# Kernel tuning notes

Measured on AMD Instinct MI355X. Metric: run time of the kernel, lower is better.

## Reference

```python
import math
import jax, jax.numpy as jnp
from jax import lax

D_MODEL = 1024
BATCH = 16
SEQ = 2048
DEPTH = 2

NSA_HEADS = 8
NSA_KV_HEADS = 2
NSA_GROUP = NSA_HEADS // NSA_KV_HEADS
NSA_HEAD_DIM = 64
NSA_BRANCHES = 3
CMP_BLOCK = 32
CMP_STRIDE = 16
CMP_HIDDEN = 128
SEL_BLOCK = 64
SEL_TOPN = 8
WINDOW = 512
NSA_Q_BLOCK = 64
FORCE_BONUS = 1000.0
GLA_HEADS = 4
GLA_DK = 64
GLA_DV = 128
GLA_GATE_RANK = 16
GLA_TAU = 16.0
GLA_CHUNK = 64
MLA_HEADS = 16
MLA_NOPE = 64
MLA_ROPE = 32
MLA_V = 64
MLA_Q_LORA = 384
MLA_KV_LORA = 256
ROPE_THETA = 10000.0
ATTN_Q_BLOCK = 128
NORM_EPS = 1e-5
NEG_INF = -1e30
DEEPNORM_ALPHA = (2 * DEPTH) ** 0.25
DEEPNORM_BETA = (8 * DEPTH) ** -0.25
N_EVEN = (DEPTH + 1) // 2
N_ODD = DEPTH // 2

NSA_Q_W = NSA_HEADS * NSA_HEAD_DIM
NSA_KV_W = NSA_BRANCHES * 2 * NSA_KV_HEADS * NSA_HEAD_DIM
NSA_GATE_W = NSA_BRANCHES * NSA_HEADS
GLA_QK_W = GLA_HEADS * GLA_DK
GLA_V_W = GLA_HEADS * GLA_DV
EVEN_SPLITS = (NSA_Q_W, NSA_KV_W, NSA_GATE_W, NSA_Q_W, GLA_QK_W, GLA_QK_W, GLA_V_W, GLA_GATE_RANK, GLA_V_W)
EVEN_IN_W = 3368
EVEN_OUT_W = NSA_Q_W + GLA_V_W
MLA_Z_W = MLA_HEADS * MLA_V
ODD_SPLITS = (MLA_Q_LORA, MLA_KV_LORA, MLA_ROPE, MLA_Z_W)
ODD_IN_W = 1696


def _split(h, sizes):
    out, off = [], 0
    for s in sizes:
        out.append(h[..., off:off + s])
        off += s
    return out


def _layernorm(x, g, b):
    xf = x.astype(jnp.float32)
    mu = jnp.mean(xf, -1, keepdims=True)
    var = jnp.mean(jnp.square(xf - mu), -1, keepdims=True)
    return ((xf - mu) * lax.rsqrt(var + NORM_EPS) * g + b).astype(x.dtype)


def _rmsnorm(x, g):
    xf = x.astype(jnp.float32)
    y = xf * lax.rsqrt(jnp.mean(jnp.square(xf), -1, keepdims=True) + NORM_EPS)
    return (y * g).astype(x.dtype)


def _alibi_slopes(n):
    return jnp.exp2(-(8.0 / n) * jnp.arange(1, n + 1, dtype=jnp.float32))


def _masked_softmax(s, mask):
    p = jax.nn.softmax(jnp.where(mask, s, NEG_INF), axis=-1)
    return p * mask


def _rope(x, pos):
    d = x.shape[-1]
    half = d // 2
    freqs = jnp.exp(-math.log(ROPE_THETA) * jnp.arange(half, dtype=jnp.float32) * 2.0 / d)
    ang = pos[:, None] * freqs[None, :]
    shape = (ang.shape[0],) + (1,) * (x.ndim - 3) + (half,)
    cos = jnp.cos(ang).reshape(shape).astype(x.dtype)
    sin = jnp.sin(ang).reshape(shape).astype(x.dtype)
    x1, x2 = x[..., :half], x[..., half:]
    return jnp.concatenate([x1 * cos - x2 * sin, x2 * cos + x1 * sin], -1)


def nsa_mixer(q, kv, gate_logits, cmp_pe, cmp_w1, cmp_w2):
    in_dtype = q.dtype
    B, S, _ = q.shape
    G, R, dh = NSA_KV_HEADS, NSA_GROUP, NSA_HEAD_DIM
    q = (q * dh ** -0.5).reshape(B, S, G, R, dh).transpose(0, 2, 3, 1, 4)
    kv = kv.reshape(B, S, NSA_BRANCHES, 2, G, dh).transpose(2, 3, 0, 4, 1, 5)
    slopes = _alibi_slopes(NSA_HEADS).reshape(G, R)[:, :, None, None]
    pos = jnp.arange(S)

    n_cmp = (S - CMP_BLOCK) // CMP_STRIDE + 1
    cmp_start = jnp.arange(n_cmp) * CMP_STRIDE
    cmp_idx = cmp_start[:, None] + jnp.arange(CMP_BLOCK)[None, :]

    def compress(t, j):
        blk = t[:, :, cmp_idx] + cmp_pe[j]
        h = jax.nn.silu(blk.reshape(B, G, n_cmp, CMP_BLOCK * dh) @ cmp_w1[j])
        return h @ cmp_w2[j]

    k_cmp = compress(kv[0, 0], 0)
    v_cmp = compress(kv[0, 1], 1)
    cmp_end = cmp_start + CMP_BLOCK - 1
    dist_c = (pos[:, None] - cmp_end[None, :]).astype(jnp.float32)
    s = jnp.einsum('bgrtd,bgnd->bgrtn', q, k_cmp).astype(jnp.float32) - slopes * dist_c
    p_cmp = _masked_softmax(s, dist_c >= 0)
    o_cmp = jnp.einsum('bgrtn,bgnd->bgrtd', p_cmp.astype(v_cmp.dtype), v_cmp)

    n_sel = S // SEL_BLOCK
    n_top = min(SEL_TOPN, n_sel)
    sel_start = jnp.arange(n_sel) * SEL_BLOCK
    overlap = jnp.clip(
        jnp.minimum(cmp_start[:, None] + CMP_BLOCK, sel_start[None, :] + SEL_BLOCK)
        - jnp.maximum(cmp_start[:, None], sel_start[None, :]), 0).astype(jnp.float32) / CMP_BLOCK
    imp = jnp.einsum('bgrtn,nj->bgtj', p_cmp, overlap)
    cur = (pos // SEL_BLOCK)[:, None]
    jj = jnp.arange(n_sel)[None, :]
    forced = (jj == 0) | (jj == cur) | (jj == cur - 1)
    imp = jnp.where(jj > cur, -1.0, imp + jnp.where(forced, FORCE_BONUS, 0.0))
    _, sel_idx = lax.top_k(imp, n_top)

    k_sel = kv[1, 0].reshape(B, G, n_sel, SEL_BLOCK, dh)
    v_sel = kv[1, 1].reshape(B, G, n_sel, SEL_BLOCK, dh)
    pad = ((0, 0), (0, 0), (WINDOW, 0), (0, 0))
    k_win = jnp.pad(kv[2, 0], pad)
    v_win = jnp.pad(kv[2, 1], pad)

    qb_len = NSA_Q_BLOCK
    n_qb = S // qb_len
    q_blocks = q.reshape(B, G, R, n_qb, qb_len, dh).transpose(3, 0, 1, 2, 4, 5)
    idx_blocks = sel_idx.reshape(B, G, n_qb, qb_len, n_top).transpose(2, 0, 1, 3, 4)
    starts = jnp.arange(n_qb) * qb_len
    bi = jnp.arange(B)[:, None, None, None]
    gi = jnp.arange(G)[None, :, None, None]
    n_keys = n_top * SEL_BLOCK

    def block(args):
        qb, ib, start = args
        tq = start + jnp.arange(qb_len)
        ks = k_sel[bi, gi, ib].reshape(B, G, qb_len, n_keys, dh)
        vs = v_sel[bi, gi, ib].reshape(B, G, qb_len, n_keys, dh)
        kpos = (ib[..., None] * SEL_BLOCK + jnp.arange(SEL_BLOCK)).reshape(B, G, qb_len, n_keys)
        d_s = (tq[:, None] - kpos).astype(jnp.float32)[:, :, None]
        s_s = jnp.einsum('bgrqd,bgqkd->bgrqk', qb, ks).astype(jnp.float32) - slopes * d_s
        p_s = _masked_softmax(s_s, d_s >= 0)
        o_s = jnp.einsum('bgrqk,bgqkd->bgrqd', p_s.astype(vs.dtype), vs)
        kw = lax.dynamic_slice_in_dim(k_win, start, qb_len + WINDOW, axis=2)
        vw = lax.dynamic_slice_in_dim(v_win, start, qb_len + WINDOW, axis=2)
        kp = start - WINDOW + jnp.arange(qb_len + WINDOW)
        d_w = tq[:, None] - kp[None, :]
        mask_w = (d_w >= 0) & (d_w < WINDOW) & (kp[None, :] >= 0)
        s_w = jnp.einsum('bgrqd,bgkd->bgrqk', qb, kw).astype(jnp.float32) - slopes * d_w.astype(jnp.float32)
        p_w = _masked_softmax(s_w, mask_w)
        o_w = jnp.einsum('bgrqk,bgkd->bgrqd', p_w.astype(vw.dtype), vw)
        return o_s, o_w

    o_sel, o_win = lax.map(block, (q_blocks, idx_blocks, starts))
    o_sel = o_sel.transpose(1, 2, 3, 0, 4, 5).reshape(B, G, R, S, dh)
    o_win = o_win.transpose(1, 2, 3, 0, 4, 5).reshape(B, G, R, S, dh)

    g = jax.nn.sigmoid(gate_logits.astype(jnp.float32)).reshape(B, S, NSA_BRANCHES, G, R)
    g = g.transpose(2, 0, 3, 4, 1)[..., None]
    o = g[0] * o_cmp + g[1] * o_sel + g[2] * o_win
    return o.transpose(0, 3, 1, 2, 4).reshape(B, S, NSA_Q_W).astype(in_dtype)


def gla_mixer(q, k, v, gate_low, w_gate, b_gate, norm_g):
    in_dtype = q.dtype
    B, S, _ = q.shape
    H, C = GLA_HEADS, GLA_CHUNK
    n = S // C

    def heads(t, d):
        return t.astype(jnp.float32).reshape(B, n, C, H, d).transpose(0, 3, 1, 2, 4)

    q = heads(q, GLA_DK) * GLA_DK ** -0.5
    k = heads(k, GLA_DK)
    v = heads(v, GLA_DV)
    log_a = jax.nn.log_sigmoid((gate_low @ w_gate + b_gate).astype(jnp.float32)) / GLA_TAU
    b = jnp.cumsum(heads(log_a, GLA_DK), axis=3)
    b_last = b[:, :, :, -1:]
    q_d = q * jnp.exp(b)
    k_d = k * jnp.exp(-b)
    causal = jnp.tril(jnp.ones((C, C), dtype=bool))
    a = jnp.where(causal, jnp.einsum('bhncd,bhnsd->bhncs', q_d, k_d), 0.0)
    o_intra = jnp.einsum('bhncs,bhnse->bhnce', a, v)
    upd = jnp.einsum('bhnsd,bhnse->nbhde', k * jnp.exp(b_last - b), v)
    decay = jnp.exp(b_last[:, :, :, 0]).transpose(2, 0, 1, 3)

    def step(state, inp):
        dec, u = inp
        return dec[..., None] * state + u, state

    _, states = lax.scan(step, jnp.zeros((B, H, GLA_DK, GLA_DV), jnp.float32), (decay, upd))
    o_inter = jnp.einsum('bhncd,nbhde->bhnce', q_d, states)
    o = _rmsnorm(o_intra + o_inter, norm_g)
    return o.transpose(0, 2, 3, 1, 4).reshape(B, S, GLA_V_W).astype(in_dtype)


def mla_mixer(c_q, c_kv, k_rope, q_norm, w_uq, kv_norm, w_ukv):
    B, S, _ = c_q.shape
    H = MLA_HEADS
    pos_f = jnp.arange(S, dtype=jnp.float32)
    q = (_rmsnorm(c_q, q_norm) @ w_uq).reshape(B, S, H, MLA_NOPE + MLA_ROPE)
    q_nope = q[..., :MLA_NOPE]
    q_rope = _rope(q[..., MLA_NOPE:], pos_f)
    kv = (_rmsnorm(c_kv, kv_norm) @ w_ukv).reshape(B, S, H, MLA_NOPE + MLA_V)
    k_nope, v = kv[..., :MLA_NOPE], kv[..., MLA_NOPE:]
    k_rope = _rope(k_rope, pos_f)
    scale = (MLA_NOPE + MLA_ROPE) ** -0.5
    n_qb = S // ATTN_Q_BLOCK
    qn_b = (q_nope * scale).reshape(B, n_qb, ATTN_Q_BLOCK, H, MLA_NOPE).transpose(1, 0, 2, 3, 4)
    qr_b = (q_rope * scale).reshape(B, n_qb, ATTN_Q_BLOCK, H, MLA_ROPE).transpose(1, 0, 2, 3, 4)
    starts = jnp.arange(n_qb) * ATTN_Q_BLOCK
    kpos = jnp.arange(S)

    def block(args):
        qn, qr, start = args
        tq = start + jnp.arange(ATTN_Q_BLOCK)
        s = (jnp.einsum('bqhd,bkhd->bhqk', qn, k_nope)
             + jnp.einsum('bqhd,bkd->bhqk', qr, k_rope)).astype(jnp.float32)
        p = _masked_softmax(s, kpos[None, :] <= tq[:, None])
        return jnp.einsum('bhqk,bkhd->bqhd', p.astype(v.dtype), v)

    o = lax.map(block, (qn_b, qr_b, starts))
    return o.transpose(1, 0, 2, 3, 4).reshape(B, S, MLA_Z_W)


def even_layer(x, w_in, cmp_pe, cmp_w1, cmp_w2, gla_w_gate, gla_b_gate, gla_norm, w_out, ln_g, ln_b):
    h = x @ w_in
    nq, nkv, ng, nz, gq, gk, gv, ga, gz = _split(h, EVEN_SPLITS)
    o_nsa = nsa_mixer(nq, nkv, ng, cmp_pe, cmp_w1, cmp_w2) * jax.nn.silu(nz)
    o_gla = gla_mixer(gq, gk, gv, ga, gla_w_gate, gla_b_gate, gla_norm) * jax.nn.silu(gz)
    y = jnp.concatenate([o_nsa, o_gla], axis=-1) @ w_out
    return _layernorm(DEEPNORM_ALPHA * x + y, ln_g, ln_b)


# ... rest of the reference not shown
```

## Files before the change

### kernel.hip

```cpp
#include <hip/hip_runtime.h>
#include <hip/hip_cooperative_groups.h>
#include <cstdio>
namespace cg = cooperative_groups;

#define DI __device__ __forceinline__
typedef unsigned short bf16_t;
typedef __attribute__((ext_vector_type(8))) short bf16x8;
typedef __attribute__((ext_vector_type(4))) short s16x4;
typedef __attribute__((ext_vector_type(16))) float f32x16;
typedef __attribute__((ext_vector_type(4))) unsigned u32x4;
#define MFMA32(a, b, c) __builtin_amdgcn_mfma_f32_32x32x16_bf16((a), (b), (c), 0, 0, 0)

constexpr int S = 2048, T = 16 * 2048;
constexpr int H0LD = 3392, H0N = 3456, H1LD = 1696, H1N = 1792;
constexpr int LDS_ROW = 144;
constexpr float LOG2E = 1.4426950408889634f;
constexpr float ALPHA = 1.4142135623730951f;
constexpr float EPS = 1e-5f;

constexpr size_t al256(size_t x) { return (x + 255) & ~size_t(255); }
constexpr size_t OFF_CTR = 0;
constexpr size_t OFF_WT_IN0 = 16384;
constexpr size_t OFF_WT_OUT0 = OFF_WT_IN0 + (size_t)H0N * 1024 * 2;
constexpr size_t OFF_WT_IN1 = OFF_WT_OUT0 + (size_t)1024 * 1024 * 2;
// ... 15 lines not shown
constexpr size_t OFF_K1 = OFF_REGC;
constexpr size_t OFF_REGD = OFF_REGC + (size_t)T * 1024 * 2;
constexpr size_t OFF_REGF = OFF_REGD + (size_t)T * 1024 * 2;
constexpr size_t OFF_KR = OFF_REGF + (size_t)T * 1024 * 2;
constexpr size_t OFF_RINV = OFF_KR + (size_t)T * 32 * 2;
constexpr size_t OFF_QD = OFF_RINV + (size_t)T * 2 * 4;
constexpr size_t OFF_OI = OFF_QD + (size_t)T * 256 * 2;
constexpr size_t OFF_ST = OFF_OI + (size_t)T * 512 * 2;
constexpr size_t OFF_DEC = OFF_ST + (size_t)2048 * 128 * 64 * 2;
constexpr size_t OFF_UPD = OFF_REGF;
constexpr size_t OFF_SSQ = OFF_DEC + (size_t)2048 * 64 * 4;
constexpr size_t WS_TOTAL = OFF_SSQ + (size_t)T * 8 * 4;
static_assert(WS_TOTAL <= (size_t)536870912, "ws budget");
static_assert(OFF_Q1 + (size_t)T * 1536 * 2 <= OFF_REGC, "regB");
static_assert(OFF_VCMPT + (size_t)16 * 2 * 64 * 128 * 2 <= OFF_REGD, "regC");

constexpr int SMEM_BYTES = 73728 + 1024 + 64;

struct Params {
  const float *x, *e_w_in, *e_cmp_pe, *e_cmp_w1, *e_cmp_w2, *e_gla_w_gate, *e_gla_b_gate, *e_gla_norm, *e_w_out, *e_ln_g, *e_ln_b;
  const float *o_w_in, *o_q_norm, *o_w_uq, *o_kv_norm, *o_w_ukv, *o_w_out, *o_ln_g, *o_ln_b;
  float* out;
  char* ws;
  int phase_begin, phase_end;
};

typedef __bf16 bf2_t __attribute__((ext_vector_type(2)));
typedef float f2_t __attribute__((ext_vector_type(2)));
DI unsigned pack2(float a, float b) { f2_t v = {a, b}; bf2_t r = __builtin_convertvector(v, bf2_t); return __builtin_bit_cast(unsigned, r); }
DI unsigned f2bf(float x) { return pack2(x, 0.f) & 0xffffu; }
DI float bflo(unsigned u) { return __uint_as_float(u << 16); }
DI float bfhi(unsigned u) { return __uint_as_float(u & 0xffff0000u); }
DI float bf2f(bf16_t s) { return __uint_as_float(((unsigned)s) << 16); }
DI int crow(int i, int h) { return (i & 3) + 8 * (i >> 2) + 4 * h; }
DI uint2 pack4(float a, float b, float c, float d) { uint2 r; r.x = pack2(a, b); r.y = pack2(c, d); return r; }
DI float fexp2(float x) { return __builtin_amdgcn_exp2f(x); }
DI float silu(float v) { return v / (1.f + __expf(-v)); }
DI bf16x8 pack8(const f32x16& x, int s8) {
  union { uint4 u; bf16x8 v; } r;
  r.u.x = pack2(x[s8 + 0], x[s8 + 1]); r.u.y = pack2(x[s8 + 2], x[s8 + 3]);
  r.u.z = pack2(x[s8 + 4], x[s8 + 5]); r.u.w = pack2(x[s8 + 6], x[s8 + 7]);
  return r.v;
}
DI bf16x8 ld2x8(const char* p) {
  union { uint4 u; bf16x8 v; } r;
  uint2 a = *(const uint2*)p, b = *(const uint2*)(p + 16);
  r.u.x = a.x; r.u.y = a.y; r.u.z = b.x; r.u.w = b.y;
  return r.v;
}

struct SrcRM { const bf16_t* base; int ld; DI const bf16_t* ptr(int row, int k0, int kc) const { return base + (size_t)row * ld + k0 + kc * 8; } };
struct SrcCmp { const bf16_t* base; DI const bf16_t* ptr(int row, int k0, int kc) const { int n = row > 126 ? 126 : row; return base + (size_t)(16 * n + (k0 >> 6)) * H0LD + kc * 8; } };

template <int PT, int QT, class SP, class SQ>
DI void gemm_tile(char* smem, const SP& sp, int prow0, const SQ& sq, int qrow0, int K, f32x16 (&acc)[PT][QT]) {
  constexpr int PB = 64 * PT * LDS_ROW, STG = 64 * (PT + QT) * LDS_ROW;
  const int tid = threadIdx.x, lane = tid & 63, w = __builtin_amdgcn_readfirstlane(tid >> 6), wp = w >> 1, wq = w & 1, r = lane & 31, h = lane >> 5;
  u32x4 rpA[2 * PT], rqA[2 * QT];
#pragma unroll
  for (int ip = 0; ip < PT; ip++)
#pragma unroll
    for (int iq = 0; iq < QT; iq++)
#pragma unroll
      for (int i = 0; i < 16; i++) acc[ip][iq][i] = 0.f;
#define GT_GLOAD(RP, RQ, K0) { _Pragma("unroll") for (int i = 0; i < 2 * PT; i++) { int c = tid + 256 * i; RP[i] = *(const u32x4*)sp.ptr(prow0 + (c >> 3), (K0), c & 7); } \
    _Pragma("unroll") for (int i = 0; i < 2 * QT; i++) { int c = tid + 256 * i; RQ[i] = *(const u32x4*)sq.ptr(qrow0 + (c >> 3), (K0), c & 7); } }
#define GT_SSTORE(RP, RQ, ST) { char* st_ = (ST); _Pragma("unroll") for (int i = 0; i < 2 * PT; i++) { int c = tid + 256 * i; *(u32x4*)(st_ + (c >> 3) * LDS_ROW + (c & 7) * 16) = RP[i]; } \
    _Pragma("unroll") for (int i = 0; i < 2 * QT; i++) { int c = tid + 256 * i; *(u32x4*)(st_ + PB + (c >> 3) * LDS_ROW + (c & 7) * 16) = RQ[i]; } }
#define GT_COMPUTE(ST) { const char* sP = (ST); const char* sQ = sP + PB; __builtin_amdgcn_iglp_opt(0); \
    _Pragma("unroll") for (int s = 0; s < 4; s++) { bf16x8 a[PT], b[QT]; \
      _Pragma("unroll") for (int ip = 0; ip < PT; ip++) a[ip] = *(const bf16x8*)(sP + ((wp * PT + ip) * 32 + r) * LDS_ROW + s * 32 + h * 16); \
      _Pragma("unroll") for (int iq = 0; iq < QT; iq++) b[iq] = *(const bf16x8*)(sQ + ((wq * QT + iq) * 32 + r) * LDS_ROW + s * 32 + h * 16); \
      _Pragma("unroll") for (int ip = 0; ip < PT; ip++) _Pragma("unroll") for (int iq = 0; iq < QT; iq++) acc[ip][iq] = MFMA32(a[ip], b[iq], acc[ip][iq]); } }
  const int nk = K >> 6;
  GT_GLOAD(rpA, rqA, 0);
  GT_SSTORE(rpA, rqA, smem);
  if (nk > 1) GT_GLOAD(rpA, rqA, 64);
  for (int kt = 0; kt < nk; kt++) {
    __syncthreads();
    if (kt + 1 < nk) {
      GT_SSTORE(rpA, rqA, smem + ((kt + 1) & 1) * STG);
      if (kt + 2 < nk) GT_GLOAD(rpA, rqA, (kt + 2) * 64);
    }
    __builtin_amdgcn_sched_barrier(0);
    GT_COMPUTE(smem + (kt & 1) * STG);
  }
  __syncthreads();
#undef GT_GLOAD
#undef GT_SSTORE
#undef GT_COMPUTE
}

DI void epi_store_bf16(char* smem, const f32x16 (&acc)[2][2], bf16_t* dst, size_t ld, int valid) {
  const int tid = threadIdx.x, lane = tid & 63, w = __builtin_amdgcn_readfirstlane(tid >> 6), wp = w >> 1, wq = w & 1, r = lane & 31, h = lane >> 5;
#pragma unroll
  for (int ip = 0; ip < 2; ip++)
#pragma unroll
    for (int iq = 0; iq < 2; iq++)
#pragma unroll
      for (int gg = 0; gg < 4; gg++)
        *(uint2*)(smem + ((wq * 2 + iq) * 32 + r) * 272 + ((wp * 2 + ip) * 32 + 8 * gg + 4 * h) * 2) = pack4(acc[ip][iq][4 * gg], acc[ip][iq][4 * gg + 1], acc[ip][iq][4 * gg + 2], acc[ip][iq][4 * gg + 3]);
  __syncthreads();
#pragma unroll
  for (int i = 0; i < 8; i++) {
    int c = tid + 256 * i; int row = c >> 4, ch = c & 15;
    if (ch * 8 < valid) *(uint4*)(dst + (size_t)row * ld + ch * 8) = *(const uint4*)(smem + row * 272 + ch * 16);
  }
  __syncthreads();
}
DI void epi_store_bf16_ssq(char* smem, const f32x16 (&acc)[2][2], bf16_t* dst, size_t ld, int valid, float* ssq) {
  int tid_ = threadIdx.x; asm volatile("" : "+v"(tid_));
  const int tid = tid_, lane = tid & 63, w = __builtin_amdgcn_readfirstlane(tid >> 6), wp = w >> 1, wq = w & 1, r = lane & 31, h = lane >> 5;
#pragma unroll
  for (int ip = 0; ip < 2; ip++)
#pragma unroll
    for (int iq = 0; iq < 2; iq++)
#pragma unroll
      for (int gg = 0; gg < 4; gg++)
        *(uint2*)(smem + ((wq * 2 + iq) * 32 + r) * 272 + ((wp * 2 + ip) * 32 + 8 * gg + 4 * h) * 2) = pack4(acc[ip][iq][4 * gg], acc[ip][iq][4 * gg + 1], acc[ip][iq][4 * gg + 2], acc[ip][iq][4 * gg + 3]);
  __syncthreads();
#pragma unroll
  for (int i = 0; i < 8; i++) {
    int c = tid + 256 * i; int row = c >> 4, ch = c & 15;
    uint4 u = *(const uint4*)(smem + row * 272 + ch * 16);
    if (ch * 8 < valid) *(uint4*)(dst + (size_t)row * ld + ch * 8) = u;
    if (ssq) {
      float a0 = bflo(u.x), a1 = bfhi(u.x), a2 = bflo(u.y), a3 = bfhi(u.y), a4 = bflo(u.z), a5 = bfhi(u.z), a6 = bflo(u.w), a7 = bfhi(u.w);
      float s = a0 * a0 + a1 * a1 + a2 * a2 + a3 * a3 + a4 * a4 + a5 * a5 + a6 * a6 + a7 * a7;
      s += __shfl_xor(s, 8); s += __shfl_xor(s, 4); s += __shfl_xor(s, 2); s += __shfl_xor(s, 1);
      if (ch == 0) ssq[row] = s;
    }
  }
  __syncthreads();
}
DI void epi_store_f32_resid(char* smem, const f32x16 (&acc)[2][2], float* dst, const float* xres, size_t ld) {
  const int tid = threadIdx.x, lane = tid & 63, w = __builtin_amdgcn_readfirstlane(tid >> 6), wp = w >> 1, wq = w & 1, r = lane & 31, h = lane >> 5;
#pragma unroll
  for (int ip = 0; ip < 2; ip++)
#pragma unroll
    for (int iq = 0; iq < 2; iq++)
#pragma unroll
      for (int gg = 0; gg < 4; gg++) {
        float4 v; v.x = acc[ip][iq][4 * gg]; v.y = acc[ip][iq][4 * gg + 1]; v.z = acc[ip][iq][4 * gg + 2]; v.w = acc[ip][iq][4 * gg + 3];
// ... 52 lines not shown
  {
    int n = tid >> 2, kq = (tid & 3) * 16;
    uint4 a, b;
    a.x = pack2(t[(kq + 0) * 65 + n], t[(kq + 1) * 65 + n]); a.y = pack2(t[(kq + 2) * 65 + n], t[(kq + 3) * 65 + n]);
    a.z = pack2(t[(kq + 4) * 65 + n], t[(kq + 5) * 65 + n]); a.w = pack2(t[(kq + 6) * 65 + n], t[(kq + 7) * 65 + n]);
    b.x = pack2(t[(kq + 8) * 65 + n], t[(kq + 9) * 65 + n]); b.y = pack2(t[(kq + 10) * 65 + n], t[(kq + 11) * 65 + n]);
    b.z = pack2(t[(kq + 12) * 65 + n], t[(kq + 13) * 65 + n]); b.w = pack2(t[(kq + 14) * 65 + n], t[(kq + 15) * 65 + n]);
    bf16_t* d = dst + (size_t)(n0 + n) * K + k0 + kq;
    *(uint4*)d = a; *(uint4*)(d + 8) = b;
  }
  __syncthreads();
}
constexpr int P0_J0 = 54 * 16, P0_J1 = P0_J0 + 256, P0_J2 = P0_J1 + 28 * 16, P0_J3 = P0_J2 + 24 * 6, P0_J4 = P0_J3 + 32 * 4,
              P0_J5 = P0_J4 + 256, P0_J6 = P0_J5 + 2 * 2 * 32, P0_J7 = P0_J6 + 2 * 2, P0_J8 = P0_J7 + 16, P0_TOTAL = P0_J8 + 4096;
DI void p0_task(const Params& p, char* smem, int idx) {
  char* ws = p.ws;
  const int tid = threadIdx.x;
  if (idx < P0_J0) { prep_tile(smem, (bf16_t*)(ws + OFF_WT_IN0), 1024, p.e_w_in, 3368, 1, nullptr, (idx >> 4) * 64, (idx & 15) * 64); return; }
  if (idx < P0_J1) { int t = idx - P0_J0; prep_tile(smem, (bf16_t*)(ws + OFF_WT_OUT0), 1024, p.e_w_out, 1024, 0, nullptr, (t >> 4) * 64, (t & 15) * 64); return; }
  if (idx < P0_J2) { int t = idx - P0_J1; prep_tile(smem, (bf16_t*)(ws + OFF_WT_IN1), 1024, p.o_w_in, 1696, 2, nullptr, (t >> 4) * 64, (t & 15) * 64); return; }
  if (idx < P0_J3) { int t = idx - P0_J2; prep_tile(smem, (bf16_t*)(ws + OFF_WT_UQ), 384, p.o_w_uq, 1536, 0, p.o_q_norm, (t / 6) * 64, (t % 6) * 64); return; }
  if (idx < P0_J4) { int t = idx - P0_J3; prep_tile(smem, (bf16_t*)(ws + OFF_WT_UKV), 256, p.o_w_ukv, 2048, 3, p.o_kv_norm, (t >> 2) * 64, (t & 3) * 64); return; }
  if (idx < P0_J5) { int t = idx - P0_J4; prep_tile(smem, (bf16_t*)(ws + OFF_WT_OUT1), 1024, p.o_w_out, 1024, 0, nullptr, (t >> 4) * 64, (t & 15) * 64); return; }
  if (idx < P0_J6) { int t = idx - P0_J5; int j = t >> 6; t &= 63; prep_tile(smem, (bf16_t*)(ws + OFF_W1T) + (size_t)j * 128 * 2048, 2048, p.e_cmp_w1 + (size_t)j * 2048 * 128, 128, 0, nullptr, (t >> 5) * 64, (t & 31) * 64); return; }
  if (idx < P0_J7) { int t = idx - P0_J6; int j = t >> 1; prep_tile(smem, (bf16_t*)(ws + OFF_W2T) + (size_t)j * 64 * 128, 128, p.e_cmp_w2 + (size_t)j * 128 * 64, 64, 0, nullptr, 0, (t & 1) * 64); return; }
  if (idx < P0_J8) {
    int t = idx - P0_J7; int j = t >> 3, mg = t & 7;
    int m = mg * 16 + (tid & 15), ks = tid >> 4;
    const float* pe = p.e_cmp_pe + (size_t)j * 2048; const float* w1 = p.e_cmp_w1 + (size_t)j * 2048 * 128;
    float acc = 0.f;
    for (int kk = ks * 128; kk < ks * 128 + 128; kk++) acc += pe[kk] * w1[(size_t)kk * 128 + m];
    float* red = (float*)smem;
    red[tid] = acc;
    __syncthreads();
    if (tid < 16) { float s = 0.f; for (int q = 0; q < 16; q++) s += red[q * 16 + tid]; ((float*)(ws + OFF_BIAS1))[j * 128 + mg * 16 + tid] = s; }
    __syncthreads();
    return;
  }
  {
    int t = idx - P0_J8;
    float4 a[4], b[4];
#pragma unroll
    for (int q = 0; q < 4; q++) { size_t e = ((size_t)(t * 4 + q) * 256 + tid) * 8; a[q] = *(const float4*)(p.x + e); b[q] = *(const float4*)(p.x + e + 4); }
#pragma unroll
    for (int q = 0; q < 4; q++) {
      size_t e = ((size_t)(t * 4 + q) * 256 + tid) * 8;
      uint4 o; o.x = pack2(a[q].x, a[q].y); o.y = pack2(a[q].z, a[q].w); o.z = pack2(b[q].x, b[q].y); o.w = pack2(b[q].z, b[q].w);
      *(uint4*)((bf16_t*)(ws + OFF_REGD) + e) = o;
    }
  }
}

constexpr int P1_TOTAL = 256 * 27;
DI void p1_tile(const Params& p, char* smem, int tm, int tn) {
  char* ws = p.ws;
  const int tid = threadIdx.x, lane = tid & 63, w = __builtin_amdgcn_readfirstlane(tid >> 6), wp = w >> 1, wq = w & 1, r = lane & 31, h = lane >> 5;
  SrcRM sx{(const bf16_t*)(ws + OFF_REGD), 1024}, sw{(const bf16_t*)(ws + OFF_WT_IN0), 1024};
  bf16_t* H0 = (bf16_t*)(ws + OFF_REGB);
  f32x16 acc[2][2];
  const int t0 = tm * 128, n0 = tn * 128;
  const bool tr = (tn == 7 || tn == 9 || (tn >= 18 && tn < 22));
  gemm_tile<2, 2>(smem, tr ? sx : sw, tr ? t0 : n0, tr ? sw : sx, tr ? n0 : t0, 1024, acc);
  if (!tr) {
    epi_store_bf16(smem, acc, H0 + (size_t)t0 * H0LD + n0, H0LD, H0LD - n0);
  } else {
    bf16_t* dst; int c0, NC;
    if (tn == 7) { dst = (bf16_t*)(ws + OFF_VTNSA); c0 = 0; NC = 256; }
    else if (tn == 9) { dst = (bf16_t*)(ws + OFF_VTNSA); c0 = 128; NC = 256; }
    else { dst = (bf16_t*)(ws + OFF_VTGLA); c0 = (tn - 18) * 128; NC = 512; }
    const int b = t0 >> 11, s0 = t0 & 2047;
    epi_store_bf16(smem, acc, dst + ((size_t)(b * NC + c0)) * 2048 + s0, 2048, 128);
  }
}

constexpr int P2_TOTAL = 128;
DI void p2_task(const Params& p, char* smem, int idx) {
  char* ws = p.ws;
  const int half = idx & 1, j = (idx >> 1) & 1, g = (idx >> 2) & 1, b = idx >> 3;
  const int tid = threadIdx.x, lane = tid & 63, w = __builtin_amdgcn_readfirstlane(tid >> 6), wp = w >> 1, wq = w & 1, r = lane & 31, h = lane >> 5;
  const bf16_t* H0 = (const bf16_t*)(ws + OFF_REGB);
  SrcCmp sa{H0 + (size_t)b * 2048 * H0LD + 512 + j * 128 + g * 64};
  SrcRM sw{(const bf16_t*)(ws + OFF_W1T) + (size_t)j * 128 * 2048, 2048};
  f32x16 acc[1][2];
  gemm_tile<1, 2>(smem, sa, half * 64, sw, 0, 2048, acc);
  const float* bias = (const float*)(ws + OFF_BIAS1) + j * 128;
  char* sH = smem; char* sW = smem + 64 * 272;
#pragma unroll
  for (int iq = 0; iq < 2; iq++) {
    int m = (wq * 2 + iq) * 32 + r; float bm = bias[m];
#pragma unroll
    for (int i = 0; i < 16; i++) {
      int nl = wp * 32 + crow(i, h);
      ((bf16_t*)(sH + nl * 272))[m] = (bf16_t)f2bf(silu(acc[0][iq][i] + bm));
    }
  }
  const bf16_t* W2T = (const bf16_t*)(ws + OFF_W2T) + (size_t)j * 64 * 128;
#pragma unroll
  for (int i = 0; i < 4; i++) { int c = tid + 256 * i; int row = c >> 4, kc = c & 15; *(uint4*)(sW + row * 272 + kc * 16) = *(const uint4*)(W2T + row * 128 + kc * 8); }
  __syncthreads();
  f32x16 o;
#pragma unroll
  for (int i = 0; i < 16; i++) o[i] = 0.f;
  if (j == 0) {
#pragma unroll
    for (int s = 0; s < 8; s++) {
      bf16x8 a = *(const bf16x8*)(sW + (wp * 32 + r) * 272 + s * 32 + h * 16);
      bf16x8 bq = *(const bf16x8*)(sH + (wq * 32 + r) * 272 + s * 32 + h * 16);
      o = MFMA32(a, bq, o);
    }
    bf16_t* KC = (bf16_t*)(ws + OFF_KCMP);
    int n = half * 64 + wq * 32 + r;
#pragma unroll
    for (int gg = 0; gg < 4; gg++)
      *(uint2*)(KC + ((size_t)((b * 2 + g) * 128 + n)) * 64 + wp * 32 + 8 * gg + 4 * h) = pack4(o[4 * gg], o[4 * gg + 1], o[4 * gg + 2], o[4 * gg + 3]);
  } else {
// ... 456 lines not shown
  for (int i = 0; i < 4; i++) { int c = tid + 256 * i; int row = c >> 3, kc = c & 7; *(uint4*)(sS + row * LDS_ROW + kc * 16) = *(const uint4*)(ST + row * 64 + kc * 8); }
  const int dv = 32 * w + r;
  float oi[2][16];
#pragma unroll
  for (int c2 = 0; c2 < 2; c2++)
#pragma unroll
    for (int i = 0; i < 16; i++) oi[c2][i] = bf2f(OI[(tok0 + 32 * c2 + crow(i, h)) * 512 + hh * 128 + dv]);
  __syncthreads();
  f32x16 o[2];
#pragma unroll
  for (int c2 = 0; c2 < 2; c2++)
#pragma unroll
    for (int i = 0; i < 16; i++) o[c2][i] = oi[c2][i];
#pragma unroll
  for (int s = 0; s < 4; s++) {
    bf16x8 bq = *(const bf16x8*)(sS + (32 * w + r) * LDS_ROW + s * 32 + h * 16);
#pragma unroll
    for (int c2 = 0; c2 < 2; c2++) {
      bf16x8 a = *(const bf16x8*)(sQ + (32 * c2 + r) * LDS_ROW + s * 32 + h * 16);
      o[c2] = MFMA32(a, bq, o[c2]);
    }
  }
#pragma unroll
  for (int c2 = 0; c2 < 2; c2++)
#pragma unroll
    for (int i = 0; i < 16; i++) sO[(32 * c2 + crow(i, h)) * 129 + dv] = o[c2][i];
  __syncthreads();
  {
    int c = tid >> 2, part = tid & 3; size_t tk = tok0 + c;
    float ssq = 0.f;
#pragma unroll
    for (int i4 = 0; i4 < 4; i4++)
#pragma unroll
      for (int e = 0; e < 8; e++) { float v = sO[c * 129 + (i4 * 4 + part) * 8 + e]; ssq += v * v; }
    ssq += __shfl_xor(ssq, 1); ssq += __shfl_xor(ssq, 2);
    float rinv = rsqrtf(ssq * (1.f / 128.f) + EPS);
#pragma unroll
    for (int i4 = 0; i4 < 4; i4++) {
      int dv0 = (i4 * 4 + part) * 8;
      uint4 z = *(const uint4*)(H0 + tk * H0LD + 2816 + hh * 128 + dv0);
      const float* ng = p.e_gla_norm + dv0; const float* so = sO + c * 129 + dv0;
      uint4 ov;
      ov.x = pack2(so[0] * rinv * ng[0] * silu(bflo(z.x)), so[1] * rinv * ng[1] * silu(bfhi(z.x)));
      ov.y = pack2(so[2] * rinv * ng[2] * silu(bflo(z.y)), so[3] * rinv * ng[3] * silu(bfhi(z.y)));
      ov.z = pack2(so[4] * rinv * ng[4] * silu(bflo(z.z)), so[5] * rinv * ng[5] * silu(bfhi(z.z)));
      ov.w = pack2(so[6] * rinv * ng[6] * silu(bflo(z.w)), so[7] * rinv * ng[7] * silu(bfhi(z.w)));
      *(uint4*)(CAT + tk * 1024 + 512 + hh * 128 + dv0) = ov;
    }
  }
  __syncthreads();
}

constexpr int OP_TILES = 256 * 8;
DI void outproj_tile(const Params& p, char* smem, int tm, int tn, int layer) {
  char* ws = p.ws;
  const int tid = threadIdx.x, lane = tid & 63, w = __builtin_amdgcn_readfirstlane(tid >> 6), wp = w >> 1, wq = w & 1, r = lane & 31, h = lane >> 5;
  const int t0 = tm * 128, n0 = tn * 128;
  SrcRM sc{(const bf16_t*)(ws + OFF_REGD), 1024}, sw{(const bf16_t*)(ws + (layer ? OFF_WT_OUT1 : OFF_WT_OUT0)), 1024};
  const float* xres = layer ? p.out : p.x;
  float* Y = (float*)(ws + OFF_REGB);
  f32x16 acc[2][2];
  gemm_tile<2, 2>(smem, sw, n0, sc, t0, 1024, acc);
  epi_store_f32_resid(smem, acc, Y + (size_t)t0 * 1024 + n0, xres + (size_t)t0 * 1024 + n0, 1024);
}
constexpr int LN_TASKS = T / 64;
DI void ln_task(const Params& p, int idx, int layer) {
  char* ws = p.ws;
  const int tid = threadIdx.x, lane = tid & 63, w = __builtin_amdgcn_readfirstlane(tid >> 6);
  const float* Y = (const float*)(ws + OFF_REGB);
  const float* lg = layer ? p.o_ln_g : p.e_ln_g; const float* lb = layer ? p.o_ln_b : p.e_ln_b;
  bf16_t* X1B = (bf16_t*)(ws + OFF_REGF);
  float4 gv[4], bv[4];
#pragma unroll
  for (int q = 0; q < 4; q++) { gv[q] = *(const float4*)(lg + q * 256 + lane * 4); bv[q] = *(const float4*)(lb + q * 256 + lane * 4); }
#pragma unroll 4
  for (int rr = 0; rr < 16; rr++) {
    size_t tok = (size_t)idx * 64 + w * 16 + rr;
    float4 v[4];
    float sum = 0.f;
#pragma unroll
    for (int q = 0; q < 4; q++) { v[q] = *(const float4*)(Y + tok * 1024 + q * 256 + lane * 4); sum += v[q].x + v[q].y + v[q].z + v[q].w; }
#pragma unroll
    for (int o = 32; o >= 1; o >>= 1) sum += __shfl_xor(sum, o);
    float mean = sum * (1.f / 1024.f);
    float sq = 0.f;
#pragma unroll
    for (int q = 0; q < 4; q++) sq += v[q].x * v[q].x + v[q].y * v[q].y + v[q].z * v[q].z + v[q].w * v[q].w;
#pragma unroll
    for (int o = 32; o >= 1; o >>= 1) sq += __shfl_xor(sq, o);
    sq = fmaxf(sq - 1024.f * mean * mean, 0.f);
#pragma unroll
    for (int q = 0; q < 4; q++) { v[q].x -= mean; v[q].y -= mean; v[q].z -= mean; v[q].w -= mean; }
    float rstd = rsqrtf(sq * (1.f / 1024.f) + EPS);
#pragma unroll
    for (int q = 0; q < 4; q++) {
      int n = q * 256 + lane * 4;
      float4 ov;
      ov.x = v[q].x * rstd * gv[q].x + bv[q].x; ov.y = v[q].y * rstd * gv[q].y + bv[q].y; ov.z = v[q].z * rstd * gv[q].z + bv[q].z; ov.w = v[q].w * rstd * gv[q].w + bv[q].w;
      *(float4*)(p.out + tok * 1024 + n) = ov;
      if (!layer) *(uint2*)(X1B + tok * 1024 + n) = pack4(ov.x, ov.y, ov.z, ov.w);
    }
  }
}

constexpr int P5_TOTAL = 256 * 14;
DI void p5_tile(const Params& p, char* smem, int tm, int tn) {
  char* ws = p.ws;
  const int tid = threadIdx.x, lane = tid & 63, w = __builtin_amdgcn_readfirstlane(tid >> 6), wp = w >> 1, wq = w & 1, r = lane & 31, h = lane >> 5;
  SrcRM sx{(const bf16_t*)(ws + OFF_REGF), 1024}, sw{(const bf16_t*)(ws + OFF_WT_IN1), 1024};
  bf16_t* H1 = (bf16_t*)(ws + OFF_H1);
  f32x16 acc[2][2];
  const int t0 = tm * 128, n0 = tn * 128;
  gemm_tile<2, 2>(smem, sw, n0, sx, t0, 1024, acc);
  if (tn == 13 && wp == 0) {
    bf16_t* KR = (bf16_t*)(ws + OFF_KR);
#pragma unroll
    for (int iq = 0; iq < 2; iq++) {
      const size_t tok = (size_t)t0 + (wq * 2 + iq) * 32 + r;
      const float pos = (float)(int)(tok & 2047);
#pragma unroll
      for (int i = 0; i < 8; i++) {
        const int d = crow(i, h);
        float freq = expf(-9.210340371976184f * ((float)d * (1.f / 16.f)));
        float ang = pos * freq; float sn = __sinf(ang), cs = __cosf(ang);
        float x1 = __uint_as_float(f2bf(acc[0][iq][i]) << 16), x2 = __uint_as_float(f2bf(acc[0][iq][i + 8]) << 16);
        KR[tok * 32 + d] = (bf16_t)f2bf(x1 * cs - x2 * sn);
        KR[tok * 32 + 16 + d] = (bf16_t)f2bf(x2 * cs + x1 * sn);
      }
    }
  }
  epi_store_bf16_ssq(smem, acc, H1 + (size_t)t0 * H1LD + n0, H1LD, H1LD - n0, tn < 5 ? (float*)(ws + OFF_SSQ) + (size_t)tn * T + t0 : nullptr);
}

constexpr int P6_Q = 256 * 12, P6_TOTAL = P6_Q + 256 * 16;
DI void p6_task(const Params& p, char* smem, const bool isq, int tm, int tn) {
  char* ws = p.ws;
  const int tid = threadIdx.x, lane = tid & 63, w = __builtin_amdgcn_readfirstlane(tid >> 6), wp = w >> 1, wq = w & 1, r = lane & 31, h = lane >> 5;
  const bf16_t* H1 = (const bf16_t*)(ws + OFF_H1);
  const int t0 = tm * 128, n0 = tn * 128;
  const int KD = isq ? 384 : 256, coff = isq ? 0 : 384;
  float* sRinv = (float*)(smem + 73728);
  if (tid < 128) {
    const float* sq = (const float*)(ws + OFF_SSQ) + (size_t)(t0 + tid);
    sRinv[tid] = isq ? rsqrtf((sq[0] + sq[T] + sq[2 * (size_t)T]) * (1.f / 384.f) + EPS) : rsqrtf((sq[3 * (size_t)T] + sq[4 * (size_t)T]) * (1.f / 256.f) + EPS);
  }
  __syncthreads();
  SrcRM sa{H1 + coff, H1LD};
  f32x16 acc[2][2];
  {
    SrcRM sw{(const bf16_t*)(ws + (isq ? OFF_WT_UQ : OFF_WT_UKV)), KD};
    const bool trv = !isq && tn >= 8;
    gemm_tile<2, 2>(smem, trv ? sa : sw, trv ? t0 : n0, trv ? sw : sa, trv ? n0 : t0, KD, acc);
  }
  if (isq || tn < 8) {
    const float qs = isq ? 0.10206207261596575f : 1.f;
#pragma unroll
    for (int iq = 0; iq < 2; iq++) {
      float sc = sRinv[(wq * 2 + iq) * 32 + r] * qs;
#pragma unroll
      for (int ip = 0; ip < 2; ip++)
#pragma unroll
        for (int i = 0; i < 16; i++) acc[ip][iq][i] *= sc;
    }
    if (isq) epi_store_bf16(smem, acc, (bf16_t*)(ws + OFF_Q1) + (size_t)t0 * 1536 + n0, 1536, 128);
    else epi_store_bf16(smem, acc, (bf16_t*)(ws + OFF_K1) + (size_t)t0 * 1024 + n0, 1024, 128);
  } else {
#pragma unroll
    for (int ip = 0; ip < 2; ip++)
#pragma unroll
      for (int i = 0; i < 16; i++) {
        float sc = sRinv[(wp * 2 + ip) * 32 + crow(i, h)];
#pragma unroll
        for (int iq = 0; iq < 2; iq++) acc[ip][iq][i] *= sc;
      }
    const int b = t0 >> 11, s0 = t0 & 2047;
    epi_store_bf16(smem, acc, (bf16_t*)(ws + OFF_REGF) + ((size_t)(b * 1024 + (n0 - 1024))) * 2048 + s0, 2048, 128);
  }
}

constexpr int P7_TOTAL = 16 * 16 * 16;
DI void mla_task(const Params& p, char* smem, int idx) {
  char* ws = p.ws;
  const int qblk = 15 - (idx >> 8), hd = idx & 15, b = (idx >> 4) & 15;
  int tid_ = threadIdx.x; asm volatile("" : "+v"(tid_));
  const int tid = tid_, lane = tid & 63, w = __builtin_amdgcn_readfirstlane(tid >> 6), r = lane & 31, h = lane >> 5;
  const int t = qblk * 128 + w * 32 + r;
  const size_t tok = (size_t)b * 2048 + t;
  const bf16_t* Q1 = (const bf16_t*)(ws + OFF_Q1);
  const bf16_t* H1 = (const bf16_t*)(ws + OFF_H1);
  bf16x8 qf[6];
#pragma unroll
  for (int s = 0; s < 6; s++) qf[s] = *(const bf16x8*)(Q1 + tok * 1536 + hd * 96 + 16 * s + 8 * h);
  {
    union { bf16x8 v; unsigned short e[8]; } a, c;
    a.v = qf[4]; c.v = qf[5];
#pragma unroll
    for (int j = 0; j < 8; j++) {
      float freq = expf(-9.210340371976184f * ((float)(8 * h + j) * (1.f / 16.f)));
      float ang = (float)t * freq; float sn = __sinf(ang), cs = __cosf(ang);
      float x1 = bf2f(a.e[j]), x2 = bf2f(c.e[j]);
      a.e[j] = (unsigned short)f2bf(x1 * cs - x2 * sn);
      c.e[j] = (unsigned short)f2bf(x2 * cs + x1 * sn);
    }
    qf[4] = a.v; qf[5] = c.v;
  }
// ... 63 lines not shown
  }
  nloc = mine > 0u ? mine : 1u; nx = cnt > 0u ? cnt : 1u;
}
DI void xcd_barrier(const XcdBarrier& b) {
  asm volatile("s_waitcnt vmcnt(0)" ::: "memory");
  __syncthreads();
  if (threadIdx.x == 0) {
    unsigned* bar = b.bar;
    __builtin_amdgcn_s_waitcnt(0);
    unsigned nloc = b.st[0], nx = b.st[1];
    if (nloc == 0u) { xcd_barrier_complete(bar, b.x, nloc, nx); b.st[0] = nloc; b.st[1] = nx; }
    const unsigned old = xb_add(&bar[XB_XSUB(b.x)], 1u);
    const unsigned gen = old / nloc;
    if (old + 1u == (gen + 1u) * nloc) {
      __builtin_amdgcn_fence(__ATOMIC_RELEASE, "agent");
      asm volatile("s_waitcnt vmcnt(0)" ::: "memory");
      const unsigned og = xb_add(&bar[XB_TOP], 1u);
      const unsigned tg = og / nx;
      if (og + 1u == (tg + 1u) * nx) xb_add(&bar[XB_TOPGEN], 1u);
      else XB_SPIN(xb_ld(&bar[XB_TOPGEN]) == tg, bar);
      __builtin_amdgcn_fence(__ATOMIC_ACQUIRE, "agent");
      xb_add(&bar[XB_XGEN(b.x)], 1u);
      asm volatile("s_waitcnt vmcnt(0)" ::: "memory");
    } else {
      XB_SPIN(xb_ld(&bar[XB_XGEN(b.x)]) == gen, bar);
      __builtin_amdgcn_fence(__ATOMIC_ACQUIRE, "agent");
      asm volatile("s_waitcnt vmcnt(0)" ::: "memory");
    }
  }
  __syncthreads();
}

__global__ void __launch_bounds__(256, 2) nsa_gla_mla_mega(Params p) {
  __shared__ __attribute__((aligned(16))) char smem[SMEM_BYTES];
  __shared__ int s_task;
  __shared__ uint4 xb_words;
  cg::grid_group grid = cg::this_grid();
  if (threadIdx.x == 0) xb_words = make_uint4(0u, 0u, 0u, 0u);
  __syncthreads();
  XcdBarrier xb = xcd_barrier_post((unsigned*)(p.ws + OFF_CTR), (volatile LAS unsigned*)&xb_words);
  if (p.phase_end == 12345) grid.sync();
  int* ctr = (int*)(p.ws + OFF_CTR + 14336);
#ifndef SKIPMASK
#define SKIPMASK 0
#endif
#define PHASE_ON(n) (!((SKIPMASK >> (n)) & 1) && p.phase_begin <= (n) && (n) < p.phase_end)
#define PHASE_SYNC(n) if (p.phase_begin <= (n) && (n) + 1 < p.phase_end) xcd_barrier(xb);
#ifndef DUPMASK
#define DUPMASK 0
#endif
#define NREP(n) (1 + ((DUPMASK >> (n)) & 1))
#define XCD_TILE_LOOP(RT, CT, RS, CS, CALL) { const int x_ = blockIdx.x & 7, rs_ = x_ / (CS), cs_ = x_ % (CS); const int nr_ = (RT) / (RS), r0_ = rs_ * nr_; \
    const int c0_ = (cs_ * (CT)) / (CS), nc_ = ((cs_ + 1) * (CT)) / (CS) - c0_; \
    for (int j_ = blockIdx.x >> 3; j_ < nr_ * nc_; j_ += gridDim.x >> 3) { const int tm = r0_ + j_ / nc_, tn = c0_ + j_ % nc_; CALL; } }
#define QUEUE_LOOP(CTR, NTASK, CALL) for (;;) { if (threadIdx.x == 0) s_task = atomicAdd(&ctr[CTR], 1); __syncthreads(); int tk = s_task; __syncthreads(); if (tk >= (NTASK)) break; CALL; __syncthreads(); }
  if (PHASE_ON(0)) for (int rep = 0; rep < NREP(0); rep++) for (int i = blockIdx.x; i < P0_TOTAL; i += gridDim.x) p0_task(p, smem, i);
  PHASE_SYNC(0)
  if (PHASE_ON(1)) for (int rep = 0; rep < NREP(1); rep++) XCD_TILE_LOOP(256, 27, 2, 4, p1_tile(p, smem, tm, tn))
  PHASE_SYNC(1)
  if (PHASE_ON(2)) for (int rep = 0; rep < NREP(2); rep++) {
    QUEUE_LOOP(3 + 8 * rep, P2_TOTAL, p2_task(p, smem, tk))
    QUEUE_LOOP(4 + 8 * rep, GLA_CHUNK_TASKS, gla_a_task(p, smem, tk))
  }
  PHASE_SYNC(2)
  if (PHASE_ON(3)) for (int rep = 0; rep < NREP(3); rep++) {
    QUEUE_LOOP(0 + 8 * rep, GLA_B_TASKS, gla_b_task(p, tk))
    QUEUE_LOOP(2 + 8 * rep, NSA_TASKS, nsa_task(p, smem, tk))
  }
  PHASE_SYNC(3)
  if (PHASE_ON(4)) for (int rep = 0; rep < NREP(4); rep++) for (int i = blockIdx.x; i < GLA_CHUNK_TASKS; i += gridDim.x) gla_c_task(p, smem, i);
  PHASE_SYNC(4)
  if (PHASE_ON(5)) for (int rep = 0; rep < NREP(5); rep++) XCD_TILE_LOOP(256, 8, 8, 1, outproj_tile(p, smem, tm, tn, 0))
  PHASE_SYNC(5)
  if (PHASE_ON(6)) for (int rep = 0; rep < NREP(6); rep++) for (int i = blockIdx.x; i < LN_TASKS; i += gridDim.x) ln_task(p, i, 0);
  PHASE_SYNC(6)
  if (PHASE_ON(7)) for (int rep = 0; rep < NREP(7); rep++) XCD_TILE_LOOP(256, 14, 4, 2, p5_tile(p, smem, tm, tn))
  PHASE_SYNC(7)
  if (PHASE_ON(9)) for (int rep = 0; rep < NREP(9); rep++) { XCD_TILE_LOOP(256, 16, 8, 1, p6_task(p, smem, false, tm, tn)) XCD_TILE_LOOP(256, 12, 8, 1, p6_task(p, smem, true, tm, tn)) }
  PHASE_SYNC(9)
  if (PHASE_ON(10)) for (int rep = 0; rep < NREP(10); rep++) {
    QUEUE_LOOP(1 + 8 * rep, P7_TOTAL, mla_task(p, smem, tk))
  }
  PHASE_SYNC(10)
  if (PHASE_ON(11)) XCD_TILE_LOOP(256, 8, 8, 1, outproj_tile(p, smem, tm, tn, 1))
  PHASE_SYNC(11)
  if (PHASE_ON(12)) for (int i = blockIdx.x; i < LN_TASKS; i += gridDim.x) ln_task(p, i, 1);
}

#ifndef N_LAUNCH_SPLIT
#define N_LAUNCH_SPLIT 0
#endif

extern "C" void kernel_launch(void* const* d_in, const int* in_sizes, int n_in, void* d_out, int out_size, void* d_ws, size_t ws_size,
                              hipStream_t stream) {
  static int grid_blocks = 0;
  if (!grid_blocks) {
    int dev = 0, cus = 0, per_cu = 0;
    hipGetDevice(&dev);
    hipDeviceGetAttribute(&cus, hipDeviceAttributeMultiprocessorCount, dev);
    hipOccupancyMaxActiveBlocksPerMultiprocessor(&per_cu, nsa_gla_mla_mega, 256, 0);
    if (per_cu < 1) per_cu = 1;
    if (per_cu > 2) per_cu = 2;
    grid_blocks = cus * per_cu;
  }
  Params p{};
  const float** f = (const float**)&p;
  for (int i = 0; i < 19; i++) f[i] = (const float*)d_in[i];
  p.out = (float*)d_out;
  p.ws = (char*)d_ws;
  (void)hipMemsetAsync((char*)d_ws + OFF_CTR, 0, 16384, stream);
#if N_LAUNCH_SPLIT
  for (int ph = 0; ph < 13; ph++) {
    p.phase_begin = ph; p.phase_end = ph + 1;
    hipLaunchKernelGGL(nsa_gla_mla_mega, dim3(grid_blocks), dim3(256), 0, stream, p);
  }
#else
  p.phase_begin = 0; p.phase_end = 13;
  void* args[] = {&p};
  hipError_t e = hipLaunchCooperativeKernel((void*)nsa_gla_mla_mega, dim3(grid_blocks), dim3(256), args, 0, stream);
  if (e != hipSuccess) fprintf(stderr, "cooperative launch failed: %s (grid %d)\n", hipGetErrorString(e), grid_blocks);
#endif
}
```

Baseline: 1.661 ms.

## Prefetch next GEMM tile's first K-slice during current tile's epilogue

The persistent tile loops now compute the coordinates of each block's next tile and pass them into gemm_tile. After the main K loop, gemm_tile issues the global loads for the next tile's first K slice into registers that persist across iterations. The next call then skips its initial load. This hides global-load latency at tile boundaries behind the epilogue stores, at the cost of extra live registers through the epilogue, which may raise register pressure or lower occupancy.

```diff
diff --git a/kernel.hip b/kernel.hip
--- a/kernel.hip
+++ b/kernel.hip
@@ -91,11 +91,13 @@
 struct SrcRM { const bf16_t* base; int ld; DI const bf16_t* ptr(int row, int k0, int kc) const { return base + (size_t)row * ld + k0 + kc * 8; } };
 struct SrcCmp { const bf16_t* base; DI const bf16_t* ptr(int row, int k0, int kc) const { int n = row > 126 ? 126 : row; return base + (size_t)(16 * n + (k0 >> 6)) * H0LD + kc * 8; } };
 
+template <int PT, int QT> struct GemmRegs { u32x4 rp[2 * PT], rq[2 * QT]; };
 template <int PT, int QT, class SP, class SQ>
-DI void gemm_tile(char* smem, const SP& sp, int prow0, const SQ& sq, int qrow0, int K, f32x16 (&acc)[PT][QT]) {
+DI void gemm_tile(char* smem, const SP& sp, int prow0, const SQ& sq, int qrow0, int K, f32x16 (&acc)[PT][QT],
+                  GemmRegs<PT, QT>& R, const bool pre, const bool has_next, const SP& nsp, int nprow0, const SQ& nsq, int nqrow0) {
   constexpr int PB = 64 * PT * LDS_ROW, STG = 64 * (PT + QT) * LDS_ROW;
   const int tid = threadIdx.x, lane = tid & 63, w = __builtin_amdgcn_readfirstlane(tid >> 6), wp = w >> 1, wq = w & 1, r = lane & 31, h = lane >> 5;
-  u32x4 rpA[2 * PT], rqA[2 * QT];
+  u32x4 (&rpA)[2 * PT] = R.rp; u32x4 (&rqA)[2 * QT] = R.rq;
 #pragma unroll
   for (int ip = 0; ip < PT; ip++)
 #pragma unroll
@@ -112,7 +114,7 @@
       _Pragma("unroll") for (int iq = 0; iq < QT; iq++) b[iq] = *(const bf16x8*)(sQ + ((wq * QT + iq) * 32 + r) * LDS_ROW + s * 32 + h * 16); \
       _Pragma("unroll") for (int ip = 0; ip < PT; ip++) _Pragma("unroll") for (int iq = 0; iq < QT; iq++) acc[ip][iq] = MFMA32(a[ip], b[iq], acc[ip][iq]); } }
   const int nk = K >> 6;
-  GT_GLOAD(rpA, rqA, 0);
+  if (!pre) GT_GLOAD(rpA, rqA, 0);
   GT_SSTORE(rpA, rqA, smem);
   if (nk > 1) GT_GLOAD(rpA, rqA, 64);
   for (int kt = 0; kt < nk; kt++) {
@@ -124,10 +126,22 @@
     __builtin_amdgcn_sched_barrier(0);
     GT_COMPUTE(smem + (kt & 1) * STG);
   }
+  if (has_next) {
+#pragma unroll
+    for (int i = 0; i < 2 * PT; i++) { int c = tid + 256 * i; rpA[i] = *(const u32x4*)nsp.ptr(nprow0 + (c >> 3), 0, c & 7); }
+#pragma unroll
+    for (int i = 0; i < 2 * QT; i++) { int c = tid + 256 * i; rqA[i] = *(const u32x4*)nsq.ptr(nqrow0 + (c >> 3), 0, c & 7); }
+  }
   __syncthreads();
 #undef GT_GLOAD
 #undef GT_SSTORE
 #undef GT_COMPUTE
+}
+
+template <int PT, int QT, class SP, class SQ>
+DI void gemm_tile(char* smem, const SP& sp, int prow0, const SQ& sq, int qrow0, int K, f32x16 (&acc)[PT][QT]) {
+  GemmRegs<PT, QT> R;
+  gemm_tile<PT, QT>(smem, sp, prow0, sq, qrow0, K, acc, R, false, false, sp, prow0, sq, qrow0);
 }
 
 DI void epi_store_bf16(char* smem, const f32x16 (&acc)[2][2], bf16_t* dst, size_t ld, int valid) {
@@ -286,7 +300,7 @@
 }
 
 constexpr int P1_TOTAL = 256 * 27;
-DI void p1_tile(const Params& p, char* smem, int tm, int tn) {
+DI void p1_tile(const Params& p, char* smem, int tm, int tn, GemmRegs<2, 2>& gr, const bool pre, const bool has_next, int tm2, int tn2) {
   char* ws = p.ws;
   const int tid = threadIdx.x, lane = tid & 63, w = __builtin_amdgcn_readfirstlane(tid >> 6), wp = w >> 1, wq = w & 1, r = lane & 31, h = lane >> 5;
   SrcRM sx{(const bf16_t*)(ws + OFF_REGD), 1024}, sw{(const bf16_t*)(ws + OFF_WT_IN0), 1024};
@@ -294,7 +308,9 @@
   f32x16 acc[2][2];
   const int t0 = tm * 128, n0 = tn * 128;
   const bool tr = (tn == 7 || tn == 9 || (tn >= 18 && tn < 22));
-  gemm_tile<2, 2>(smem, tr ? sx : sw, tr ? t0 : n0, tr ? sw : sx, tr ? n0 : t0, 1024, acc);
+  const bool tr2 = (tn2 == 7 || tn2 == 9 || (tn2 >= 18 && tn2 < 22));
+  const int t02 = tm2 * 128, n02 = tn2 * 128;
+  gemm_tile<2, 2>(smem, tr ? sx : sw, tr ? t0 : n0, tr ? sw : sx, tr ? n0 : t0, 1024, acc, gr, pre, has_next, tr2 ? sx : sw, tr2 ? t02 : n02, tr2 ? sw : sx, tr2 ? n02 : t02);
   if (!tr) {
     epi_store_bf16(smem, acc, H0 + (size_t)t0 * H0LD + n0, H0LD, H0LD - n0);
   } else {
@@ -857,7 +873,7 @@
 }
 
 constexpr int OP_TILES = 256 * 8;
-DI void outproj_tile(const Params& p, char* smem, int tm, int tn, int layer) {
+DI void outproj_tile(const Params& p, char* smem, int tm, int tn, int layer, GemmRegs<2, 2>& gr, const bool pre, const bool has_next, int tm2, int tn2) {
   char* ws = p.ws;
   const int tid = threadIdx.x, lane = tid & 63, w = __builtin_amdgcn_readfirstlane(tid >> 6), wp = w >> 1, wq = w & 1, r = lane & 31, h = lane >> 5;
   const int t0 = tm * 128, n0 = tn * 128;
@@ -865,7 +881,7 @@
   const float* xres = layer ? p.out : p.x;
   float* Y = (float*)(ws + OFF_REGB);
   f32x16 acc[2][2];
-  gemm_tile<2, 2>(smem, sw, n0, sc, t0, 1024, acc);
+  gemm_tile<2, 2>(smem, sw, n0, sc, t0, 1024, acc, gr, pre, has_next, sw, tn2 * 128, sc, tm2 * 128);
   epi_store_f32_resid(smem, acc, Y + (size_t)t0 * 1024 + n0, xres + (size_t)t0 * 1024 + n0, 1024);
 }
 constexpr int LN_TASKS = T / 64;
@@ -909,14 +925,14 @@
 }
 
 constexpr int P5_TOTAL = 256 * 14;
-DI void p5_tile(const Params& p, char* smem, int tm, int tn) {
+DI void p5_tile(const Params& p, char* smem, int tm, int tn, GemmRegs<2, 2>& gr, const bool pre, const bool has_next, int tm2, int tn2) {
   char* ws = p.ws;
   const int tid = threadIdx.x, lane = tid & 63, w = __builtin_amdgcn_readfirstlane(tid >> 6), wp = w >> 1, wq = w & 1, r = lane & 31, h = lane >> 5;
   SrcRM sx{(const bf16_t*)(ws + OFF_REGF), 1024}, sw{(const bf16_t*)(ws + OFF_WT_IN1), 1024};
   bf16_t* H1 = (bf16_t*)(ws + OFF_H1);
   f32x16 acc[2][2];
   const int t0 = tm * 128, n0 = tn * 128;
-  gemm_tile<2, 2>(smem, sw, n0, sx, t0, 1024, acc);
+  gemm_tile<2, 2>(smem, sw, n0, sx, t0, 1024, acc, gr, pre, has_next, sw, tn2 * 128, sx, tm2 * 128);
   if (tn == 13 && wp == 0) {
     bf16_t* KR = (bf16_t*)(ws + OFF_KR);
 #pragma unroll
@@ -938,7 +954,7 @@
 }
 
 constexpr int P6_Q = 256 * 12, P6_TOTAL = P6_Q + 256 * 16;
-DI void p6_task(const Params& p, char* smem, const bool isq, int tm, int tn) {
+DI void p6_task(const Params& p, char* smem, const bool isq, int tm, int tn, GemmRegs<2, 2>& gr, const bool pre, const bool has_next, int tm2, int tn2) {
   char* ws = p.ws;
   const int tid = threadIdx.x, lane = tid & 63, w = __builtin_amdgcn_readfirstlane(tid >> 6), wp = w >> 1, wq = w & 1, r = lane & 31, h = lane >> 5;
   const bf16_t* H1 = (const bf16_t*)(ws + OFF_H1);
@@ -955,7 +971,9 @@
   {
     SrcRM sw{(const bf16_t*)(ws + (isq ? OFF_WT_UQ : OFF_WT_UKV)), KD};
     const bool trv = !isq && tn >= 8;
-    gemm_tile<2, 2>(smem, trv ? sa : sw, trv ? t0 : n0, trv ? sw : sa, trv ? n0 : t0, KD, acc);
+    const bool trv2 = !isq && tn2 >= 8;
+    const int t02 = tm2 * 128, n02 = tn2 * 128;
+    gemm_tile<2, 2>(smem, trv ? sa : sw, trv ? t0 : n0, trv ? sw : sa, trv ? n0 : t0, KD, acc, gr, pre, has_next, trv2 ? sa : sw, trv2 ? t02 : n02, trv2 ? sw : sa, trv2 ? n02 : t02);
   }
   if (isq || tn < 8) {
     const float qs = isq ? 0.10206207261596575f : 1.f;
@@ -1125,11 +1143,13 @@
 #define NREP(n) (1 + ((DUPMASK >> (n)) & 1))
 #define XCD_TILE_LOOP(RT, CT, RS, CS, CALL) { const int x_ = blockIdx.x & 7, rs_ = x_ / (CS), cs_ = x_ % (CS); const int nr_ = (RT) / (RS), r0_ = rs_ * nr_; \
     const int c0_ = (cs_ * (CT)) / (CS), nc_ = ((cs_ + 1) * (CT)) / (CS) - c0_; \
-    for (int j_ = blockIdx.x >> 3; j_ < nr_ * nc_; j_ += gridDim.x >> 3) { const int tm = r0_ + j_ / nc_, tn = c0_ + j_ % nc_; CALL; } }
+    GemmRegs<2, 2> gr; bool pre = false; const int nt_ = nr_ * nc_, st_ = gridDim.x >> 3; \
+    for (int j_ = blockIdx.x >> 3; j_ < nt_; j_ += st_) { const int tm = r0_ + j_ / nc_, tn = c0_ + j_ % nc_; const int j2_ = j_ + st_; const bool has_next = j2_ < nt_; \
+      const int tm2 = r0_ + j2_ / nc_, tn2 = c0_ + j2_ % nc_; CALL; pre = has_next; } }
 #define QUEUE_LOOP(CTR, NTASK, CALL) for (;;) { if (threadIdx.x == 0) s_task = atomicAdd(&ctr[CTR], 1); __syncthreads(); int tk = s_task; __syncthreads(); if (tk >= (NTASK)) break; CALL; __syncthreads(); }
   if (PHASE_ON(0)) for (int rep = 0; rep < NREP(0); rep++) for (int i = blockIdx.x; i < P0_TOTAL; i += gridDim.x) p0_task(p, smem, i);
   PHASE_SYNC(0)
-  if (PHASE_ON(1)) for (int rep = 0; rep < NREP(1); rep++) XCD_TILE_LOOP(256, 27, 2, 4, p1_tile(p, smem, tm, tn))
+  if (PHASE_ON(1)) for (int rep = 0; rep < NREP(1); rep++) XCD_TILE_LOOP(256, 27, 2, 4, p1_tile(p, smem, tm, tn, gr, pre, has_next, tm2, tn2))
   PHASE_SYNC(1)
   if (PHASE_ON(2)) for (int rep = 0; rep < NREP(2); rep++) {
     QUEUE_LOOP(3 + 8 * rep, P2_TOTAL, p2_task(p, smem, tk))
@@ -1143,19 +1163,19 @@
   PHASE_SYNC(3)
   if (PHASE_ON(4)) for (int rep = 0; rep < NREP(4); rep++) for (int i = blockIdx.x; i < GLA_CHUNK_TASKS; i += gridDim.x) gla_c_task(p, smem, i);
   PHASE_SYNC(4)
-  if (PHASE_ON(5)) for (int rep = 0; rep < NREP(5); rep++) XCD_TILE_LOOP(256, 8, 8, 1, outproj_tile(p, smem, tm, tn, 0))
+  if (PHASE_ON(5)) for (int rep = 0; rep < NREP(5); rep++) XCD_TILE_LOOP(256, 8, 8, 1, outproj_tile(p, smem, tm, tn, 0, gr, pre, has_next, tm2, tn2))
   PHASE_SYNC(5)
   if (PHASE_ON(6)) for (int rep = 0; rep < NREP(6); rep++) for (int i = blockIdx.x; i < LN_TASKS; i += gridDim.x) ln_task(p, i, 0);
   PHASE_SYNC(6)
-  if (PHASE_ON(7)) for (int rep = 0; rep < NREP(7); rep++) XCD_TILE_LOOP(256, 14, 4, 2, p5_tile(p, smem, tm, tn))
+  if (PHASE_ON(7)) for (int rep = 0; rep < NREP(7); rep++) XCD_TILE_LOOP(256, 14, 4, 2, p5_tile(p, smem, tm, tn, gr, pre, has_next, tm2, tn2))
   PHASE_SYNC(7)
-  if (PHASE_ON(9)) for (int rep = 0; rep < NREP(9); rep++) { XCD_TILE_LOOP(256, 16, 8, 1, p6_task(p, smem, false, tm, tn)) XCD_TILE_LOOP(256, 12, 8, 1, p6_task(p, smem, true, tm, tn)) }
+  if (PHASE_ON(9)) for (int rep = 0; rep < NREP(9); rep++) { XCD_TILE_LOOP(256, 16, 8, 1, p6_task(p, smem, false, tm, tn, gr, pre, has_next, tm2, tn2)) XCD_TILE_LOOP(256, 12, 8, 1, p6_task(p, smem, true, tm, tn, gr, pre, has_next, tm2, tn2)) }
   PHASE_SYNC(9)
   if (PHASE_ON(10)) for (int rep = 0; rep < NREP(10); rep++) {
     QUEUE_LOOP(1 + 8 * rep, P7_TOTAL, mla_task(p, smem, tk))
   }
   PHASE_SYNC(10)
-  if (PHASE_ON(11)) XCD_TILE_LOOP(256, 8, 8, 1, outproj_tile(p, smem, tm, tn, 1))
+  if (PHASE_ON(11)) XCD_TILE_LOOP(256, 8, 8, 1, outproj_tile(p, smem, tm, tn, 1, gr, pre, has_next, tm2, tn2))
   PHASE_SYNC(11)
   if (PHASE_ON(12)) for (int i = blockIdx.x; i < LN_TASKS; i += gridDim.x) ln_task(p, i, 1);
 }
```

Measured after the change: 1.657 ms. About the same (-0.3%).
